# Performance work log

Measured on AMD Instinct MI355X. Metric: run time of the kernel, lower is better.

Reference implementation:

```python
"""Hybrid bidirectional encoder trunk (1 layer) applied to two request groups with shared weights.

Inputs:  x_prompt (BATCH, SEQ, D_MODEL), x_sample (DEC_BATCH, DEC_SEQ, D_MODEL), plus weights.
Outputs: (y_prompt (BATCH, SEQ, D_MODEL), y_sample (DEC_BATCH, DEC_SEQ, D_MODEL)).

Per layer: RMSNorm -> one combined input projection whose columns feed
  branch A: bidirectional S5 diagonal complex state-space layer (associative scan) + GLU to D_MODEL,
  branch B: bidirectional HGRN2 gated linear recurrence with state expansion (chunkwise) + per-head RMSNorm,
            swish output gate, projection to D_MODEL,
  per-channel sigmoid gates (from the same projection) merge the two branches, one output projection,
  residual add; RMSNorm -> PEER product-key single-neuron expert retrieval -> residual add.
Final RMSNorm. 16 learned meta tokens are prepended and dropped from the outputs.
"""
import math
import jax, jax.numpy as jnp
from jax import lax
import numpy as np

D_MODEL = 1024
BATCH = 1
SEQ = 16384
DEPTH = 1
DEC_BATCH = 2
DEC_SEQ = 16384

N_META = 16
EPS = 1e-6
S5_WIDTH = D_MODEL // 2
S5_GROUP = 16
S5_GROUPS = S5_WIDTH // S5_GROUP
S5_STATE = 64
S5_DT_MIN = 0.001
S5_DT_MAX = 0.1
HG_WIDTH = D_MODEL // 2
HG_HEAD_DIM = 128
HG_HEADS = HG_WIDTH // HG_HEAD_DIM
HG_CHUNK = 64
HG_PAD = HG_CHUNK - N_META
PEER_HEADS = 8
PEER_KEYS = 128
PEER_EXPERTS = PEER_KEYS * PEER_KEYS
PEER_QDIM = 256
PEER_HALF = PEER_QDIM // 2
PEER_TOPK = 16
PEER_BLOCK = 256
IN_SIZES = (S5_WIDTH, HG_WIDTH, HG_WIDTH, HG_WIDTH, HG_WIDTH, HG_WIDTH, D_MODEL, D_MODEL)
IN_COLS = S5_WIDTH + 5 * HG_WIDTH + 2 * D_MODEL


def rmsnorm(x, g):
    xf = x.astype(jnp.float32)
    y = xf * lax.rsqrt(jnp.mean(xf * xf, axis=-1, keepdims=True) + EPS) * g.astype(jnp.float32)
    return y.astype(x.dtype)


def _s5_combine(e1, e2):
    a1, b1 = e1
    a2, b2 = e2
    return a1 * a2, a2 * b1 + b2


def s5_mixer(u, lam_re, lam_im, log_step, b_re, b_im, c_re, c_im, d_skip):
    bsz, t, _ = u.shape
    f32 = jnp.float32
    uf = u.astype(f32).reshape(bsz, t, S5_GROUPS, S5_GROUP)
    bu = lax.complex(jnp.einsum('gnc,btgc->btgn', b_re.astype(f32), uf),
                     jnp.einsum('gnc,btgc->btgn', b_im.astype(f32), uf))
    state = None
    for direction in (0, 1):
        lam = lax.complex(lam_re[direction].astype(f32), lam_im[direction].astype(f32))
        step = jnp.exp(log_step[direction].astype(f32))[:, None]
        lam_bar = jnp.exp(lam * step)
        x_in = bu * ((lam_bar - 1.0) / lam)
        a = jnp.broadcast_to(lam_bar, x_in.shape)
        _, xs = lax.associative_scan(_s5_combine, (a, x_in), axis=1, reverse=(direction == 1))
        state = xs if state is None else state + xs
    c_mat = lax.complex(c_re.astype(f32), c_im.astype(f32))
    y = jnp.real(jnp.einsum('gcn,btgn->btgc', c_mat, state)).reshape(bsz, t, S5_WIDTH)
    y = y + d_skip.astype(f32) * u.astype(f32)
    return y.astype(u.dtype)


def hgrn2_chunked(q, log_f, k, v):
    bsz, t, h, dk = q.shape
    dv = v.shape[-1]
    n = t // HG_CHUNK

    def to_chunks(z):
        return z.reshape(bsz, n, HG_CHUNK, h, z.shape[-1]).transpose(1, 0, 3, 2, 4)

    qc, gc, kc, vc = to_chunks(q), to_chunks(log_f), to_chunks(k), to_chunks(v)
    b = jnp.cumsum(gc, axis=3)
    b_last = b[:, :, :, -1:, :]
    q_dec = qc * jnp.exp(b)
    k_inv = kc * jnp.exp(-b)
    k_end = kc * jnp.exp(b_last - b)
    mask = jnp.tril(jnp.ones((HG_CHUNK, HG_CHUNK), dtype=bool))
    scores = jnp.where(mask, jnp.einsum('nbhtd,nbhsd->nbhts', q_dec, k_inv), 0.0)
    o_intra = jnp.einsum('nbhts,nbhsv->nbhtv', scores, vc)
    chunk_kv = jnp.einsum('nbhsd,nbhsv->nbhdv', k_end, vc)
    decay = jnp.exp(b_last[:, :, :, 0, :])

    def step(s_prev, xs):
        q_d, dec, kv = xs
        o = jnp.einsum('bhtd,bhdv->bhtv', q_d, s_prev)
        return dec[..., None] * s_prev + kv, o

    s0 = jnp.zeros((bsz, h, dk, dv), jnp.float32)
    _, o_inter = lax.scan(step, s0, (q_dec, decay, chunk_kv))
    o = o_intra + o_inter
    return o.transpose(1, 0, 3, 2, 4).reshape(bsz, t, h, dv)


def hgrn2_mixer(q_pre, f_fwd, f_bwd, i_in, lb, norm_g):
    bsz, t, _ = q_pre.shape

    def heads(z):
        return z.astype(jnp.float32).reshape(bsz, t, HG_HEADS, HG_HEAD_DIM)

    def pad(z):
        return jnp.pad(z, ((0, 0), (HG_PAD, 0), (0, 0), (0, 0)))

    def flip(z):
        return jnp.flip(z, axis=1)

    q = pad(jax.nn.silu(heads(q_pre)))
    v = pad(heads(i_in))
    lbh = lb.astype(jnp.float32).reshape(HG_HEADS, HG_HEAD_DIM)
    o = None
    for direction, f_pre in enumerate((f_fwd, f_bwd)):
        g = lbh + (1.0 - lbh) * jax.nn.sigmoid(heads(f_pre))
        log_f = pad(jnp.log(g))
        k = pad(1.0 - g)
        if direction == 0:
            od = hgrn2_chunked(q, log_f, k, v)
        else:
            od = flip(hgrn2_chunked(flip(q), flip(log_f), flip(k), flip(v)))
        o = od if o is None else o + od
    o = o[:, HG_PAD:]
    o = o * lax.rsqrt(jnp.mean(o * o, axis=-1, keepdims=True) + EPS)
    return o.reshape(bsz, t, HG_WIDTH) * norm_g.astype(jnp.float32)


def peer(h, w_q, keys, u_tab, v_tab):
    bsz, t, d = h.shape
    flat = h.reshape(-1, d)
    n = flat.shape[0]
    nblk = -(-n // PEER_BLOCK)
    flat = jnp.pad(flat, ((0, nblk * PEER_BLOCK - n), (0, 0))).reshape(nblk, PEER_BLOCK, d)

    def block(hb):
        q = (hb @ w_q).reshape(PEER_BLOCK, PEER_HEADS, 2, PEER_HALF)
        s = jnp.einsum('nhpd,hpkd->nhpk', q, keys).astype(jnp.float32)
        s_top, i_top = lax.top_k(s, PEER_TOPK)
        cand = s_top[:, :, 0, :, None] + s_top[:, :, 1, None, :]
        c_top, c_idx = lax.top_k(cand.reshape(PEER_BLOCK, PEER_HEADS, PEER_TOPK * PEER_TOPK), PEER_TOPK)
        i1 = jnp.take_along_axis(i_top[:, :, 0], c_idx // PEER_TOPK, axis=-1)
        i2 = jnp.take_along_axis(i_top[:, :, 1], c_idx % PEER_TOPK, axis=-1)
        expert = i1 * PEER_KEYS + i2
        gate = jax.nn.softmax(c_top, axis=-1)
        act = jax.nn.gelu(jnp.einsum('nd,nhkd->nhk', hb, u_tab[expert]).astype(jnp.float32), approximate=False)
        return jnp.einsum('nhk,nhkd->nd', (gate * act).astype(hb.dtype), v_tab[expert])

    out = lax.map(block, flat).reshape(-1, d)[:n]
    return out.reshape(bsz, t, d)


def encoder(x, meta, norm1_g, w_in, s5_lam_re, s5_lam_im, s5_log_step, s5_b_re, s5_b_im,
            s5_c_re, s5_c_im, s5_d, w_glu, hg_lb, hg_norm_g, w_hg_out, w_out, norm2_g,
            peer_wq, peer_keys, peer_u, peer_v, final_g):
    bsz = x.shape[0]
    meta_b = jnp.broadcast_to(meta.astype(x.dtype)[None], (bsz, N_META, D_MODEL))
    hs = jnp.concatenate([meta_b, x], axis=1)
    lbs = jnp.cumsum(jax.nn.softmax(hg_lb.astype(jnp.float32), axis=0), axis=0)
    split_at = [int(c) for c in np.cumsum(IN_SIZES)[:-1]]
    for l in range(DEPTH):
        h = rmsnorm(hs, norm1_g[l])
        z = h @ w_in[l]
        u_s5, q_pre, f_fwd, f_bwd, i_in, o_gate, gate_a, gate_b = jnp.split(z, split_at, axis=-1)
        y_s5 = s5_mixer(u_s5, s5_lam_re[l], s5_lam_im[l], s5_log_step[l], s5_b_re[l], s5_b_im[l],
                        s5_c_re[l], s5_c_im[l], s5_d[l])
        ga, gb = jnp.split(jax.nn.gelu(y_s5, approximate=False) @ w_glu[l], 2, axis=-1)
        y_a = ga * jax.nn.sigmoid(gb)
        y_hg = hgrn2_mixer(q_pre, f_fwd, f_bwd, i_in, lbs[l], hg_norm_g[l]) * jax.nn.silu(o_gate.astype(jnp.float32))
        y_b = y_hg.astype(hs.dtype) @ w_hg_out[l]
        mixed = jax.nn.sigmoid(gate_a) * y_a + jax.nn.sigmoid(gate_b) * y_b
        hs = hs + mixed @ w_out[l]
        hs = hs + peer(rmsnorm(hs, norm2_g[l]), peer_wq[l], peer_keys[l], peer_u[l], peer_v[l])
    return rmsnorm(hs, final_g)[:, N_META:]


def setup_inputs(seed: int = 0) -> dict:
    key = jax.random.key(seed)
    ks = jax.random.split(key, 26)
    f32 = jnp.float32

    def nrm(k, shape, s):
        return jax.random.normal(k, shape, f32) * s

    lam_shape = (DEPTH, 2, S5_GROUPS, S5_STATE)
    n_idx = jnp.arange(S5_STATE, dtype=f32)
    log_lo, log_hi = math.log(S5_DT_MIN), math.log(S5_DT_MAX)
    return {
        "x_prompt": nrm(ks[0], (BATCH, SEQ, D_MODEL), 1.0),
        "x_sample": nrm(ks[1], (DEC_BATCH, DEC_SEQ, D_MODEL), 1.0),
        "meta": nrm(ks[2], (N_META, D_MODEL), 1.0),
        "norm1_g": 1.0 + nrm(ks[3], (DEPTH, D_MODEL), 0.01),
        "w_in": nrm(ks[4], (DEPTH, D_MODEL, IN_COLS), D_MODEL ** -0.5),
        "s5_lam_re": -0.5 + nrm(ks[5], lam_shape, 0.01),
        "s5_lam_im": math.pi * n_idx + nrm(ks[6], lam_shape, 0.01),
        "s5_log_step": log_lo + jax.random.uniform(ks[7], (DEPTH, 2, S5_GROUPS), f32) * (log_hi - log_lo),
        "s5_b_re": nrm(ks[8], (DEPTH, S5_GROUPS, S5_STATE, S5_GROUP), (2 * S5_GROUP) ** -0.5),
        "s5_b_im": nrm(ks[9], (DEPTH, S5_GROUPS, S5_STATE, S5_GROUP), (2 * S5_GROUP) ** -0.5),
        "s5_c_re": nrm(ks[10], (DEPTH, S5_GROUPS, S5_GROUP, S5_STATE), S5_STATE ** -0.5),
        "s5_c_im": nrm(ks[11], (DEPTH, S5_GROUPS, S5_GROUP, S5_STATE), S5_STATE ** -0.5),
        "s5_d": nrm(ks[12], (DEPTH, S5_WIDTH), 1.0),
        "w_glu": nrm(ks[13], (DEPTH, S5_WIDTH, 2 * D_MODEL), S5_WIDTH ** -0.5),
        "hg_lb": nrm(ks[14], (DEPTH + 1, HG_WIDTH), 0.1),
        "hg_norm_g": 1.0 + nrm(ks[15], (DEPTH, HG_WIDTH), 0.01),
        "w_hg_out": nrm(ks[16], (DEPTH, HG_WIDTH, D_MODEL), HG_WIDTH ** -0.5),
        "w_out": nrm(ks[17], (DEPTH, D_MODEL, D_MODEL), D_MODEL ** -0.5),
        "norm2_g": 1.0 + nrm(ks[18], (DEPTH, D_MODEL), 0.01),
        "peer_wq": nrm(ks[19], (DEPTH, D_MODEL, PEER_HEADS * PEER_QDIM), D_MODEL ** -0.5),
        "peer_keys": nrm(ks[20], (DEPTH, PEER_HEADS, 2, PEER_KEYS, PEER_HALF), PEER_HALF ** -0.5),
        "peer_u": nrm(ks[21], (DEPTH, PEER_EXPERTS, D_MODEL), D_MODEL ** -0.5),
        "peer_v": nrm(ks[22], (DEPTH, PEER_EXPERTS, D_MODEL), 0.2),
        "final_g": 1.0 + nrm(ks[23], (D_MODEL,), 0.01),
    }


def reference(x_prompt, x_sample, meta, norm1_g, w_in, s5_lam_re, s5_lam_im, s5_log_step, s5_b_re,
              s5_b_im, s5_c_re, s5_c_im, s5_d, w_glu, hg_lb, hg_norm_g, w_hg_out, w_out, norm2_g,
              peer_wq, peer_keys, peer_u, peer_v, final_g):
    y_prompt = encoder(x_prompt, meta, norm1_g, w_in, s5_lam_re, s5_lam_im, s5_log_step, s5_b_re,
                       s5_b_im, s5_c_re, s5_c_im, s5_d, w_glu, hg_lb, hg_norm_g, w_hg_out, w_out,
                       norm2_g, peer_wq, peer_keys, peer_u, peer_v, final_g)
    y_sample = encoder(x_sample, meta, norm1_g, w_in, s5_lam_re, s5_lam_im, s5_log_step, s5_b_re,
                       s5_b_im, s5_c_re, s5_c_im, s5_d, w_glu, hg_lb, hg_norm_g, w_hg_out, w_out,
                       norm2_g, peer_wq, peer_keys, peer_u, peer_v, final_g)
    return (y_prompt, y_sample)
```

## Files before the change

### kernel.hip

```cpp
#include <hip/hip_runtime.h>
#include <hip/hip_cooperative_groups.h>
#include <cstdio>
#include <cstdint>
#include <cmath>
namespace cg = cooperative_groups;

typedef unsigned short u16;
typedef __attribute__((ext_vector_type(8))) short bf16x8;
typedef __attribute__((ext_vector_type(16))) float f32x16;

#define MFMA32(a, b, c) __builtin_amdgcn_mfma_f32_32x32x16_bf16((a), (b), (c), 0, 0, 0)
#define ROWMAP(r, lane) (((r) & 3) + 8 * ((r) >> 2) + 4 * ((lane) >> 5))

constexpr int TP = 16448;
constexpr int NP = 3 * TP;
constexpr int NCH = 257;
constexpr int NCHT = 771;
constexpr int NR = 49152;
constexpr int ZLD = 2560;
constexpr int NTHR = 512;
constexpr int VSM = 64512;
constexpr int SMEM_BYTES = 2 * 256 * 136 * 2;

constexpr size_t OFF_WIN = 0;
constexpr size_t OFF_WGLU = OFF_WIN + 5120ull * 1024 * 2;
constexpr size_t OFF_WHG = OFF_WGLU + 2048ull * 512 * 2;
constexpr size_t OFF_WOUT = OFF_WHG + 1024ull * 512 * 2;
constexpr size_t OFF_WQ = OFF_WOUT + 1024ull * 1024 * 2;
constexpr size_t OFF_KEYS = OFF_WQ + 2048ull * 1024 * 2;
constexpr size_t OFF_H = OFF_KEYS + 16ull * 128 * 128 * 2;
constexpr size_t OFF_ZA = OFF_H + (size_t)NP * 1024 * 2;
constexpr size_t OFF_KV = OFF_ZA + (size_t)NP * 2560 * 2;
constexpr size_t OFF_DEC = OFF_KV + 8ull * 257 * 16384 * 2;
constexpr size_t OFF_YHG = OFF_DEC + 8ull * 257 * 128 * 4;
constexpr size_t OFF_CNT = OFF_YHG + (size_t)NP * 512 * 2;
constexpr size_t OFF_RSS = OFF_CNT + 256;
constexpr size_t WS_TOTAL = OFF_RSS + (size_t)NR * 16;
constexpr size_t O2_PW = 0;
constexpr size_t O2_COEF = O2_PW + 32ull * 2 * 65 * 64 * 8;
constexpr size_t O2_KTAB = O2_COEF + 32ull * 2 * 64 * 8;
constexpr size_t O2_MCAT = O2_KTAB + 32ull * 2 * 64 * 256 * 4;
constexpr size_t O2_QM = O2_MCAT + 32ull * 1024 * 1280 * 2;
constexpr size_t O2_E = O2_QM + 32ull * 256 * 1024 * 2;
constexpr size_t O2_CARRY = O2_E + 32ull * 771 * 256 * 4;
constexpr size_t O2_YS5 = O2_CARRY + 32ull * 771 * 256 * 2;
constexpr size_t O2_TOTAL = O2_YS5 + (size_t)NP * 512 * 2;
static_assert(WS_TOTAL <= 536870912ull, "ws too big");
static_assert(O2_TOTAL <= 201326592ull, "out scratch too big");

struct Params {
  const float* in[24];
  float* out;
  char* ws;
};


__device__ __forceinline__ int tid_() { int v = threadIdx.x; asm volatile("" : "+v"(v)); return v; }
__device__ __forceinline__ int bid_() { int v = blockIdx.x; asm volatile("" : "+s"(v)); return v; }
#define IDX_DECL const int tidx_ = tid_(); const int bidx_ = bid_(); (void)tidx_; (void)bidx_;
typedef __attribute__((ext_vector_type(2))) __bf16 bf16v2_t;
typedef __attribute__((ext_vector_type(2))) float f32v2_t;
__device__ __forceinline__ u16 f2bf(float f) { return __builtin_bit_cast(u16, (__bf16)f); }
__device__ __forceinline__ float bf2f(u16 h) { return __uint_as_float(((unsigned)h) << 16); }
__device__ __forceinline__ unsigned pack2(float a, float b) { f32v2_t v = {a, b}; return __builtin_bit_cast(unsigned, __builtin_convertvector(v, bf16v2_t)); }
__device__ __forceinline__ float lo2f(unsigned u) { return __uint_as_float(u << 16); }
__device__ __forceinline__ float hi2f(unsigned u) { return __uint_as_float(u & 0xFFFF0000u); }
__device__ __forceinline__ float sigm(float x) { return __builtin_amdgcn_rcpf(1.f + __expf(-x)); }
__device__ __forceinline__ float silu(float x) { return x * __builtin_amdgcn_rcpf(1.f + __expf(-x)); }
__device__ __forceinline__ float gelu(float x) {
  const float a = fabsf(x) * 0.70710678118654752f;
  const float t = __builtin_amdgcn_rcpf(1.f + 0.3275911f * a);
  const float poly = t * (0.254829592f + t * (-0.284496736f + t * (1.421413741f + t * (-1.453152027f + t * 1.061405429f))));
  const float q = poly * __expf(-a * a);
  return 0.5f * x * ((x >= 0.f) ? (2.f - q) : q);
}
__device__ __forceinline__ const float* xrow(const Params& p, int r) {
  return (r < 16384) ? (p.in[0] + (size_t)r * 1024) : (p.in[1] + (size_t)(r - 16384) * 1024);
}
__device__ __forceinline__ float wsum(float v) {
  v += __shfl_xor(v, 1); v += __shfl_xor(v, 2); v += __shfl_xor(v, 4);
  v += __shfl_xor(v, 8); v += __shfl_xor(v, 16); v += __shfl_xor(v, 32);
  return v;
}
__device__ __forceinline__ void ins16(float (&a)[16], float v) {
#pragma unroll
  for (int j = 0; j < 16; j++) { float hi = fmaxf(a[j], v); v = fminf(a[j], v); a[j] = hi; }
}
__device__ __forceinline__ uint4 zero4() { return make_uint4(0u, 0u, 0u, 0u); }


__device__ __forceinline__ bool xcd_tile(int it, int MT, int NT, int& mt, int& nt) {
  IDX_DECL
  constexpr int MH = 4;
  const int x = bidx_ & 7, lb = bidx_ >> 3, nb = gridDim.x >> 3;
  const int L = lb + it * nb;
  const int per = NT * MH;
  const int jr = L / per, q = L - jr * per;
  const int r = x + 8 * jr;
  mt = r * MH + (q % MH); nt = q / MH;
  return r * MH < MT;
}

template <class LA, class LB>
__device__ __forceinline__ void gemm_main(f32x16 (&acc)[2][2], const int K, LA la, LB lb, char* smem, const int tid) {
  u16* sA = (u16*)smem;
  u16* sB = sA + 128 * 72;
  const int lane = tid & 63, w = tid >> 6, wm = w >> 1, wn = w & 1;
#pragma unroll
  for (int i = 0; i < 2; i++)
#pragma unroll
    for (int j = 0; j < 2; j++)
#pragma unroll
      for (int r = 0; r < 16; r++) acc[i][j][r] = 0.f;
  uint4 ra[4], rb[4];
#pragma unroll
  for (int i = 0; i < 4; i++) {
    const int id = tid + 256 * i;
    ra[i] = la(id >> 3, (id & 7) * 8);
    rb[i] = lb(id >> 3, (id & 7) * 8);
  }
  for (int k0 = 0; k0 < K; k0 += 64) {
    __syncthreads();
#pragma unroll
    for (int i = 0; i < 4; i++) {
      const int id = tid + 256 * i;
      const int r = id >> 3, kc = (id & 7) * 8;
      *(uint4*)&sA[r * 72 + kc] = ra[i];
      *(uint4*)&sB[r * 72 + kc] = rb[i];
    }
    __syncthreads();
    if (k0 + 64 < K) {
#pragma unroll
      for (int i = 0; i < 4; i++) {
        const int id = tid + 256 * i;
        ra[i] = la(id >> 3, k0 + 64 + (id & 7) * 8);
        rb[i] = lb(id >> 3, k0 + 64 + (id & 7) * 8);
      }
    }
#pragma unroll
    for (int kk = 0; kk < 4; kk++) {
      const int ko = kk * 16 + 8 * (lane >> 5);
      const bf16x8 a0 = *(const bf16x8*)&sA[(64 * wm + (lane & 31)) * 72 + ko];
      const bf16x8 a1 = *(const bf16x8*)&sA[(64 * wm + 32 + (lane & 31)) * 72 + ko];
      const bf16x8 b0 = *(const bf16x8*)&sB[(64 * wn + (lane & 31)) * 72 + ko];
      const bf16x8 b1 = *(const bf16x8*)&sB[(64 * wn + 32 + (lane & 31)) * 72 + ko];
      acc[0][0] = MFMA32(a0, b0, acc[0][0]);
      acc[0][1] = MFMA32(a0, b1, acc[0][1]);
      acc[1][0] = MFMA32(a1, b0, acc[1][0]);
      acc[1][1] = MFMA32(a1, b1, acc[1][1]);
    }
  }
}


typedef __attribute__((ext_vector_type(4))) float f32x4;
__device__ __forceinline__ int lds_byte(int r, int c) {
  const int st = (r >> 4) * 2 + (c >> 5), ob = (r & 15) * 64 + (c & 31) * 2;
  return st * 1024 + (ob ^ (((ob >> 9) & 1) << 5));
}
__device__ __forceinline__ void stage_rc(int b, int& R, int& C) {
  const int st = b >> 10, sb = b & 1023, swz = sb ^ (((sb >> 9) & 1) << 5);
  R = (st >> 1) * 16 + (swz >> 6);
  C = (st & 1) * 32 + ((swz & 63) >> 1);
}
#define WAIT_V0() asm volatile("s_waitcnt vmcnt(0)" ::: "memory")
template <class PA, class PB>
__device__ __forceinline__ void gemm512(f32x4 (&acc)[8][4], const int K, PA pa, PB pb, char* smem, const int tid) {
  constexpr int TILE_B = 256 * 64 * 2, STAGE_B = 2 * TILE_B;
  const int wid = tid >> 6, lane = tid & 63, wr = wid >> 2, wc = wid & 3, fr = lane & 15, fq = lane >> 4;
  int sR[4], sC[4];
#pragma unroll
  for (int i = 0; i < 4; i++) stage_rc(wid * 1024 + i * 8192 + lane * 16, sR[i], sC[i]);
#pragma unroll
  for (int m = 0; m < 8; m++)
#pragma unroll
    for (int n = 0; n < 4; n++) { acc[m][n][0] = 0.f; acc[m][n][1] = 0.f; acc[m][n][2] = 0.f; acc[m][n][3] = 0.f; }
#define GLDS_STAGE(buf, kt)                                                                                   \
  _Pragma("unroll") for (int i = 0; i < 4; i++) {                                                             \
    __builtin_amdgcn_global_load_lds((const unsigned*)pa(sR[i], (kt) * 64 + sC[i]),                           \
                                     (unsigned*)(smem + (buf) * STAGE_B + wid * 1024 + i * 8192), 16, 0, 0);  \
    __builtin_amdgcn_global_load_lds((const unsigned*)pb(sR[i], (kt) * 64 + sC[i]),                           \
                                     (unsigned*)(smem + (buf) * STAGE_B + TILE_B + wid * 1024 + i * 8192), 16, 0, 0); \
  }
  __syncthreads();
  GLDS_STAGE(0, 0)
  WAIT_V0();
  __syncthreads();
  const int nt = K >> 6;
  for (int t = 0; t < nt; t++) {
    const int cur = t & 1;
    if (t + 1 < nt) { GLDS_STAGE(cur ^ 1, t + 1) }
    const char* sa = smem + cur * STAGE_B;
    const char* sb = sa + TILE_B;
#pragma unroll
    for (int ks = 0; ks < 2; ks++) {
      bf16x8 At[8], Bf[4];
#pragma unroll
      for (int m = 0; m < 8; m++) At[m] = *(const bf16x8*)(sa + lds_byte(wr * 128 + m * 16 + fr, ks * 32 + fq * 8));
#pragma unroll
// ... 292 lines not shown
          z.w = pack2((1.f - sigm(a1.z - b1.z)) * sigm(-lo2f(z.w)), (1.f - sigm(a1.w - b1.w)) * sigm(-hi2f(z.w)));
        }
        if (gm < NP) *(uint4*)(Z + (size_t)gm * ZLD + n0 + c8) = z;
      }
    } else {
      if (n0 < 512) {
#pragma unroll 2
        for (int q = 0; q < 16; q++) {
          const int id = te + 512 * q, row = id >> 5, c8 = (id & 31) * 8;
          uint4 z = *(const uint4*)&Ct[row * 264 + c8];
          z = MAP8(z, silu);
          uint4* dst = (uint4*)(YHG + (size_t)(m0 + row) * 512 + n0 + c8);
          *dst = mul8(*dst, z);
        }
      } else {
#pragma unroll 2
        for (int q = 0; q < 16; q++) {
          const int id = te + 512 * q, row = id >> 5, c8 = (id & 31) * 8;
          uint4 z = *(const uint4*)&Ct[row * 264 + c8];
          z = MAP8(z, sigm);
          *(uint4*)(Z + (size_t)(m0 + row) * 2048 + (n0 - 512) + c8) = z;
        }
      }
    }
#undef MAP8
  }
}

__device__ __forceinline__ void ph_s5_mpart(const Params& p) {
  IDX_DECL
  const float* KT = (const float*)((char*)p.out + O2_KTAB);
  u16* MC = (u16*)((char*)p.out + O2_MCAT);
  const float* dsk = p.in[12];
  for (int it = bidx_ * NTHR + tidx_; it < 32 * 1024 * 64; it += gridDim.x * NTHR) {
    const int s = it & 63, nrow = (it >> 6) & 1023, g = it >> 16;
    const int t = nrow >> 4, c = nrow & 15;
    float v[16];
#pragma unroll
    for (int q = 0; q < 16; q++) v[q] = 0.f;
    if (t >= s) {
      const float4* kf = (const float4*)(KT + ((size_t)(((g * 2 + 0) * 64 + (t - s)) * 16 + c)) * 16);
#pragma unroll
      for (int q = 0; q < 4; q++) { const float4 x = kf[q]; v[4 * q] += x.x; v[4 * q + 1] += x.y; v[4 * q + 2] += x.z; v[4 * q + 3] += x.w; }
    }
    if (s >= t) {
      const float4* kb = (const float4*)(KT + ((size_t)(((g * 2 + 1) * 64 + (s - t)) * 16 + c)) * 16);
#pragma unroll
      for (int q = 0; q < 4; q++) { const float4 x = kb[q]; v[4 * q] += x.x; v[4 * q + 1] += x.y; v[4 * q + 2] += x.z; v[4 * q + 3] += x.w; }
    }
    if (t == s) {
      const float dd = dsk[g * 16 + c];
#pragma unroll
      for (int q = 0; q < 16; q++) v[q] += (q == c) ? dd : 0.f;
    }
    uint4 o0, o1;
    o0.x = pack2(v[0], v[1]); o0.y = pack2(v[2], v[3]); o0.z = pack2(v[4], v[5]); o0.w = pack2(v[6], v[7]);
    o1.x = pack2(v[8], v[9]); o1.y = pack2(v[10], v[11]); o1.z = pack2(v[12], v[13]); o1.w = pack2(v[14], v[15]);
    uint4* dst = (uint4*)(MC + ((size_t)(g * 1024 + nrow)) * 1280 + s * 16);
    dst[0] = o0; dst[1] = o1;
  }
}

__device__ __forceinline__ void ph_s5_egemm(const Params& p, char* smem) {
  IDX_DECL
  const u16* ZA = (const u16*)(p.ws + OFF_ZA);
  const u16* QM = (const u16*)((char*)p.out + O2_QM);
  float* E = (float*)((char*)p.out + O2_E);
  const int tid = tidx_;
  for (int tile = bidx_; tile < 32 * 4; tile += gridDim.x) {
    const int g = tile >> 2, mt = tile & 3;
    const int m0 = mt * 256;
    f32x4 acc[8][4];
    const u16* Ab = ZA + (size_t)m0 * 64 * ZLD + g * 16;
    const u16* Bb = QM + (size_t)g * 256 * 1024;
    auto pa = [&](int r, int k) -> const u16* { return Ab + ((size_t)(r * 64 + (k >> 4)) * ZLD + (k & 15)); };
    auto pb = [&](int r, int k) -> const u16* { return Bb + (r * 1024 + k); };
    gemm512(acc, 1024, pa, pb, smem, tid);
    EPI_DECL
#pragma unroll
    for (int m = 0; m < 8; m++)
#pragma unroll
      for (int n = 0; n < 4; n++)
#pragma unroll
        for (int j = 0; j < 4; j++) {
          const int mm = m0 + 128 * ewr + 16 * m + 4 * efq + j;
          const int nn = 64 * ewc + 16 * n + efr;
          if (mm < NCHT) E[((size_t)(g * NCHT + mm)) * 256 + nn] = acc[m][n][j];
        }
  }
}

__device__ __forceinline__ void ph_s5_carry(const Params& p) {
  IDX_DECL
  const float2* PW = (const float2*)((char*)p.out + O2_PW);
  const float* E = (const float*)((char*)p.out + O2_E);
  u16* CY = (u16*)((char*)p.out + O2_CARRY);
  for (int it = bidx_ * NTHR + tidx_; it < 3 * 32 * 2 * 64; it += gridDim.x * NTHR) {
    const int n = it & 63, dir = (it >> 6) & 1, g = (it >> 7) & 31, seq = it >> 12;
    const float2 a = PW[((g * 2 + dir) * 65 + 64) * 64 + n];
    const size_t base = ((size_t)(g * NCHT + seq * NCH)) * 256 + dir * 128 + n;
    float cr = 0.f, ci = 0.f;
    for (int c0 = 0; c0 < 256; c0 += 32) {
      float er[32], ei[32];
#pragma unroll
      for (int j = 0; j < 32; j++) {
        const int c = dir ? 256 - (c0 + j) : c0 + j;
        er[j] = E[base + (size_t)c * 256]; ei[j] = E[base + (size_t)c * 256 + 64];
      }
#pragma unroll
      for (int j = 0; j < 32; j++) {
        const int c = dir ? 256 - (c0 + j) : c0 + j;
        CY[base + (size_t)c * 256] = f2bf(cr); CY[base + (size_t)c * 256 + 64] = f2bf(ci);
        const float nr = a.x * cr - a.y * ci + er[j], ni = a.x * ci + a.y * cr + ei[j];
        cr = nr; ci = ni;
      }
    }
    const int c = dir ? 0 : 256;
    CY[base + (size_t)c * 256] = f2bf(cr); CY[base + (size_t)c * 256 + 64] = f2bf(ci);
  }
}

__device__ __forceinline__ void ph_s5_final(const Params& p, char* smem) {
  IDX_DECL
  const u16* ZA = (const u16*)(p.ws + OFF_ZA);
  const u16* MC = (const u16*)((char*)p.out + O2_MCAT);
  const u16* CY = (const u16*)((char*)p.out + O2_CARRY);
  u16* YS = (u16*)((char*)p.out + O2_YS5);
  const int tid = tidx_;
  u16* Ct = (u16*)smem;
  for (int tile = bidx_; tile < 32 * 3 * 4; tile += gridDim.x) {
    const int nt = tile & 3, seq = (tile >> 2) % 3, g = tile / 12;
    const int mbase = seq * NCH + 1, n0 = nt * 256;
    f32x4 acc[8][4];
    const u16* Au = ZA + (size_t)mbase * 64 * ZLD + g * 16;
    const u16* Ac = CY + ((size_t)(g * NCHT + mbase)) * 256;
    const u16* Bb = MC + ((size_t)(g * 1024 + n0)) * 1280;
    auto pa = [&](int r, int k) -> const u16* {
      return (k < 1024) ? (Au + ((size_t)(r * 64 + (k >> 4)) * ZLD + (k & 15))) : (Ac + (r * 256 + (k - 1024)));
    };
    auto pb = [&](int r, int k) -> const u16* { return Bb + (r * 1280 + k); };
    gemm512(acc, 1280, pa, pb, smem, tid);
    EPI_DECL
    STAGE512(Ct, gelu(v_))
    __syncthreads();
#pragma unroll 4
    for (int q = 0; q < 16; q++) {
      const int id = te + 512 * q, row = id >> 5, c8 = (id & 31) * 8;
      const int m = mbase + row, n = n0 + c8;
      *(uint4*)(YS + ((size_t)m * 64 + (n >> 4)) * 512 + g * 16 + (n & 15)) = *(const uint4*)&Ct[row * 264 + c8];
    }
  }
}

__device__ __forceinline__ void ph_h1(const Params& p, int seq, char* smem0) {
  IDX_DECL
  char* smem = smem0 + (tidx_ >> 8) * VSM;
  u16* VT = (u16*)smem;
  u16* KT = VT + 128 * 72;
  float* tot = (float*)(KT + 128 * 72);
  const u16* ZA = (const u16*)(p.ws + OFF_ZA);
  u16* KV = (u16*)(p.ws + OFF_KV);
  float* DEC = (float*)(p.ws + OFF_DEC);
  const int tid = tidx_ & 255, lane = tid & 63, w = tid >> 6, d = tid & 127, hf = tid >> 7;
  const int vbid = bidx_ * 2 + (tidx_ >> 8), vgrid = gridDim.x * 2;
  for (int tile0 = 0; tile0 < 256 * 8; tile0 += vgrid) {
    const int tile = min(tile0 + vbid, 256 * 8 - 1);
    const int hd = tile & 7, h = hd >> 1, dir = hd & 1;
    const int c = (tile >> 3) + dir;
    const size_t row0 = (size_t)seq * TP + c * 64 + hf * 32;
    const u16* kp = ZA + row0 * ZLD + 1024 + dir * 512 + h * 128 + d;
    const u16* vp = ZA + row0 * ZLD + 2048 + h * 128 + d;
    float kv[32], vv[32];
    float t = 0.f;
#pragma unroll
    for (int s = 0; s < 32; s++) { kv[s] = bf2f(kp[(size_t)s * ZLD]); vv[s] = bf2f(vp[(size_t)s * ZLD]); }
#pragma unroll
    for (int s = 0; s < 32; s++) t += __logf(1.f - kv[s]);
    __syncthreads();
    tot[hf * 128 + d] = t;
#pragma unroll
    for (int s8 = 0; s8 < 4; s8++) {
      uint4 o;
      o.x = pack2(vv[s8 * 8 + 0], vv[s8 * 8 + 1]); o.y = pack2(vv[s8 * 8 + 2], vv[s8 * 8 + 3]);
      o.z = pack2(vv[s8 * 8 + 4], vv[s8 * 8 + 5]); o.w = pack2(vv[s8 * 8 + 6], vv[s8 * 8 + 7]);
      *(uint4*)&VT[d * 72 + hf * 32 + s8 * 8] = o;
    }
    __syncthreads();
    const float other = tot[(hf ^ 1) * 128 + d];
    if (dir == 0) {
      float run = (hf == 0) ? other : 0.f;
#pragma unroll
      for (int s = 31; s >= 0; s--) { const float lg = __logf(1.f - kv[s]); kv[s] = kv[s] * __expf(run); run += lg; }
    } else {
      float run = (hf == 1) ? other : 0.f;
#pragma unroll
      for (int s = 0; s < 32; s++) { const float lg = __logf(1.f - kv[s]); kv[s] = kv[s] * __expf(run); run += lg; }
    }
#pragma unroll
    for (int s8 = 0; s8 < 4; s8++) {
      uint4 o;
      o.x = pack2(kv[s8 * 8 + 0], kv[s8 * 8 + 1]); o.y = pack2(kv[s8 * 8 + 2], kv[s8 * 8 + 3]);
      o.z = pack2(kv[s8 * 8 + 4], kv[s8 * 8 + 5]); o.w = pack2(kv[s8 * 8 + 6], kv[s8 * 8 + 7]);
      *(uint4*)&KT[d * 72 + hf * 32 + s8 * 8] = o;
    }
    if (hf == 0) DEC[(hd * NCH + c) * 128 + d] = __expf(t + other);
    __syncthreads();
    f32x16 acc[4];
#pragma unroll
    for (int j = 0; j < 4; j++)
#pragma unroll
      for (int r = 0; r < 16; r++) acc[j][r] = 0.f;
#pragma unroll
    for (int kk = 0; kk < 4; kk++) {
      const int ko = kk * 16 + 8 * (lane >> 5);
      const bf16x8 a = *(const bf16x8*)&VT[(32 * w + (lane & 31)) * 72 + ko];
#pragma unroll
      for (int j = 0; j < 4; j++) {
        const bf16x8 b = *(const bf16x8*)&KT[(32 * j + (lane & 31)) * 72 + ko];
        acc[j] = MFMA32(a, b, acc[j]);
      }
    }
    u16* dst = KV + ((size_t)(hd * NCH + c)) * 16384;
#pragma unroll
    for (int j = 0; j < 4; j++)
#pragma unroll
      for (int r = 0; r < 16; r++) {
        const int v = 32 * w + ROWMAP(r, lane), dd = 32 * j + (lane & 31);
        dst[v * 128 + dd] = f2bf(acc[j][r]);
      }
  }
}

__device__ __forceinline__ void ph_h2(const Params& p) {
  IDX_DECL
  u16* KV = (u16*)(p.ws + OFF_KV);
  const float* DEC = (const float*)(p.ws + OFF_DEC);
  for (int e = bidx_ * NTHR + tidx_; e < 8 * 16384; e += gridDim.x * NTHR) {
    const int hd = e >> 14, vd = e & 16383, d = vd & 127, dir = hd & 1;
    u16* base = KV + (size_t)hd * NCH * 16384 + vd;
    const float* dec = DEC + hd * NCH * 128 + d;
    float S = 0.f;
    for (int c0 = 0; c0 < 256; c0 += 32) {
      float kv[32], dc[32];
#pragma unroll
      for (int j = 0; j < 32; j++) {
        const int c = dir ? 256 - (c0 + j) : c0 + j;
        kv[j] = bf2f(base[(size_t)c * 16384]); dc[j] = dec[c * 128];
      }
#pragma unroll
      for (int j = 0; j < 32; j++) {
        const int c = dir ? 256 - (c0 + j) : c0 + j;
        base[(size_t)c * 16384] = f2bf(S);
        S = dc[j] * S + kv[j];
      }
    }
    const int c = dir ? 0 : 256;
    base[(size_t)c * 16384] = f2bf(S);
  }
}

__device__ __forceinline__ void ph_h3(const Params& p, int seq, char* smem0) {
  IDX_DECL
  char* smem = smem0 + (tidx_ >> 8) * VSM;
  u16* Qt = (u16*)smem;
  u16* Kt = Qt + 64 * 136;
  u16* VT = Kt + 64 * 136;
  u16* At = VT + 128 * 72;
  float* tot = (float*)(At + 64 * 72);
  float* part = tot + 256;
  const u16* ZA = (const u16*)(p.ws + OFF_ZA);
  const u16* KV = (const u16*)(p.ws + OFF_KV);
  u16* YHG = (u16*)(p.ws + OFF_YHG);
  const float* ng = p.in[15];
  const int tid = tidx_ & 255, lane = tid & 63, w = tid >> 6, d = tid & 127, hf = tid >> 7;
  const int wm2 = w >> 1, wn2 = w & 1;
  const int vbid = bidx_ * 2 + (tidx_ >> 8), vgrid = gridDim.x * 2;
  for (int tile0 = 0; tile0 < 256 * 4; tile0 += vgrid) {
    const int tile = min(tile0 + vbid, 256 * 4 - 1);
    const int c = (tile >> 2) + 1, h = tile & 3;
    const size_t row0 = (size_t)seq * TP + c * 64;
    f32x16 o[2];
#pragma unroll
    for (int i = 0; i < 2; i++)
#pragma unroll
      for (int r = 0; r < 16; r++) o[i][r] = 0.f;
    for (int dir = 0; dir < 2; dir++) {
      const int hd = h * 2 + dir;
      const u16* kp = ZA + (row0 + hf * 32) * ZLD + 1024 + dir * 512 + h * 128 + d;
      const u16* qp = ZA + (row0 + hf * 32) * ZLD + 512 + h * 128 + d;
      const u16* vp = ZA + (row0 + hf * 32) * ZLD + 2048 + h * 128 + d;
      float t = 0.f;
#pragma unroll
      for (int s = 0; s < 32; s++) t += __logf(1.f - bf2f(kp[(size_t)s * ZLD]));
      __syncthreads();
      tot[hf * 128 + d] = t;
      if (dir == 0) {
#pragma unroll 2
        for (int s8 = 0; s8 < 4; s8++) {
          float vv[8];
#pragma unroll
          for (int q = 0; q < 8; q++) vv[q] = bf2f(vp[(size_t)(s8 * 8 + q) * ZLD]);
          uint4 o4;
          o4.x = pack2(vv[0], vv[1]); o4.y = pack2(vv[2], vv[3]); o4.z = pack2(vv[4], vv[5]); o4.w = pack2(vv[6], vv[7]);
          *(uint4*)&VT[d * 72 + hf * 32 + s8 * 8] = o4;
        }
      }
      __syncthreads();
      const float other = tot[(hf ^ 1) * 128 + d];
      if (dir == 0) {
        float run = hf ? other : 0.f;
#pragma unroll 1
        for (int sb = 0; sb < 32; sb += 8) {
          float kk_[8], qq_[8];
#pragma unroll
          for (int q = 0; q < 8; q++) { kk_[q] = bf2f(kp[(size_t)(sb + q) * ZLD]); qq_[q] = bf2f(qp[(size_t)(sb + q) * ZLD]); }
#pragma unroll
          for (int q = 0; q < 8; q++) {
            run += __logf(1.f - kk_[q]);
            Qt[(hf * 32 + sb + q) * 136 + d] = f2bf(qq_[q] * __expf(run));
            Kt[(hf * 32 + sb + q) * 136 + d] = f2bf(kk_[q] * __expf(fminf(-run, 80.f)));
          }
        }
      } else {
        float run = hf ? 0.f : other;
#pragma unroll 1
        for (int sb = 24; sb >= 0; sb -= 8) {
          float kk_[8], qq_[8];
#pragma unroll
          for (int q = 0; q < 8; q++) { kk_[q] = bf2f(kp[(size_t)(sb + q) * ZLD]); qq_[q] = bf2f(qp[(size_t)(sb + q) * ZLD]); }
#pragma unroll
          for (int q = 7; q >= 0; q--) {
            run += __logf(1.f - kk_[q]);
            Qt[(hf * 32 + sb + q) * 136 + d] = f2bf(qq_[q] * __expf(run));
            Kt[(hf * 32 + sb + q) * 136 + d] = f2bf(kk_[q] * __expf(fminf(-run, 80.f)));
          }
        }
      }
      __syncthreads();
      f32x16 sc;
#pragma unroll
      for (int r = 0; r < 16; r++) sc[r] = 0.f;
#pragma unroll
      for (int kk = 0; kk < 8; kk++) {
        const int ko = kk * 16 + 8 * (lane >> 5);
        const bf16x8 a = *(const bf16x8*)&Qt[(32 * wm2 + (lane & 31)) * 136 + ko];
        const bf16x8 b = *(const bf16x8*)&Kt[(32 * wn2 + (lane & 31)) * 136 + ko];
        sc = MFMA32(a, b, sc);
      }
#pragma unroll
      for (int r = 0; r < 16; r++) {
        const int tt = 32 * wm2 + ROWMAP(r, lane), ss = 32 * wn2 + (lane & 31);
        const bool keep = dir ? (ss >= tt) : (ss <= tt);
        At[tt * 72 + ss] = f2bf(keep ? sc[r] : 0.f);
      }
      __syncthreads();
#pragma unroll
      for (int kk = 0; kk < 4; kk++) {
        const int ko = kk * 16 + 8 * (lane >> 5);
        const bf16x8 b = *(const bf16x8*)&VT[(32 * w + (lane & 31)) * 72 + ko];
#pragma unroll
        for (int i = 0; i < 2; i++) {
          const bf16x8 a = *(const bf16x8*)&At[(32 * i + (lane & 31)) * 72 + ko];
          o[i] = MFMA32(a, b, o[i]);
        }
      }
      const u16* Sp = KV + ((size_t)(hd * NCH + c)) * 16384 + (32 * w + (lane & 31)) * 128;
#pragma unroll
      for (int kk = 0; kk < 8; kk++) {
        const int ko = kk * 16 + 8 * (lane >> 5);
        const bf16x8 b = *(const bf16x8*)(Sp + ko);
#pragma unroll
        for (int i = 0; i < 2; i++) {
          const bf16x8 a = *(const bf16x8*)&Qt[(32 * i + (lane & 31)) * 136 + ko];
          o[i] = MFMA32(a, b, o[i]);
        }
      }
    }
#pragma unroll
    for (int i = 0; i < 2; i++)
#pragma unroll
      for (int r = 0; r < 16; r++) {
        float s2 = o[i][r] * o[i][r];
        s2 += __shfl_xor(s2, 1); s2 += __shfl_xor(s2, 2); s2 += __shfl_xor(s2, 4);
        s2 += __shfl_xor(s2, 8); s2 += __shfl_xor(s2, 16);
        if ((lane & 31) == 0) part[w * 64 + 32 * i + ROWMAP(r, lane)] = s2;
      }
    __syncthreads();
    const int vcol = h * 128 + 32 * w + (lane & 31);
    const float gn = ng[vcol];
#pragma unroll
    for (int i = 0; i < 2; i++)
#pragma unroll
      for (int r = 0; r < 16; r++) {
        const int tt = 32 * i + ROWMAP(r, lane);
        const float ms = (part[tt] + part[64 + tt] + part[128 + tt] + part[192 + tt]) * (1.f / 128.f);
        YHG[(row0 + tt) * 512 + vcol] = f2bf(o[i][r] * rsqrtf(ms + 1e-6f) * gn);
      }
  }
}

__device__ __forceinline__ void ph_g2(const Params& p, char* smem) {
  IDX_DECL
  const u16* A = (const u16*)((char*)p.out + O2_YS5);
  const u16* W = (const u16*)(p.ws + OFF_WGLU);
  const u16* ZB = (const u16*)(p.ws + OFF_ZA);
  u16* MIX = (u16*)(p.ws + OFF_H);
  const int tid = tidx_;
  u16* Ct = (u16*)smem;
  for (int tile = bidx_; tile < (NR / 256) * 8; tile += gridDim.x) {
    const int mt = tile >> 3, nt = tile & 7;
    const int m0 = prow(mt * 256), n0 = nt * 256;
    f32x4 acc[8][4];
    const u16* Ab = A + (size_t)m0 * 512;
    const u16* Bb = W + (size_t)n0 * 512;
    auto pa = [&](int r, int k) -> const u16* { return Ab + (r * 512 + k); };
    auto pb = [&](int r, int k) -> const u16* { return Bb + (r * 512 + k); };
    gemm512(acc, 512, pa, pb, smem, tid);
    EPI_DECL
    STAGE512(Ct, v_)
    __syncthreads();
    const int cb = n0 >> 1;
#pragma unroll 2
    for (int q = 0; q < 8; q++) {
      const int id = te + 512 * q, row = id >> 4, oc = (id & 15) * 8;
      const size_t gm = (size_t)(m0 + row);
      const u16* cp = &Ct[row * 264 + (oc >> 4) * 32 + (oc & 15)];
      const uint4 ga = *(const uint4*)cp, gb = *(const uint4*)(cp + 16);
      const uint4 sg = *(const uint4*)(ZB + gm * 2048 + cb + oc);
      uint4 o;
      o.x = pack2(lo2f(sg.x) * lo2f(ga.x) * sigm(lo2f(gb.x)), hi2f(sg.x) * hi2f(ga.x) * sigm(hi2f(gb.x)));
      o.y = pack2(lo2f(sg.y) * lo2f(ga.y) * sigm(lo2f(gb.y)), hi2f(sg.y) * hi2f(ga.y) * sigm(hi2f(gb.y)));
// ... 346 lines not shown
  for (;;) {
    unsigned g0 = 0;
    if (lane == 0) g0 = atomicAdd(cnt, 1u);
    const int grp = (int)__builtin_amdgcn_readfirstlane(g0);
    if (grp >= NR / 4) break;
    const int base = grp * 4;
    wave_sync();
    if (lane < 32) {
      const int tk = lane >> 3, hh = lane & 7;
      const int token = base + tk;
      const float* t1 = TK + ((size_t)token * 16 + hh * 2) * 16;
      const float* t2 = t1 + 16;
      float s1[16], s2[16];
#pragma unroll
      for (int q = 0; q < 4; q++) {
        const float4 x = ((const float4*)t1)[q], y = ((const float4*)t2)[q];
        s1[4 * q] = x.x; s1[4 * q + 1] = x.y; s1[4 * q + 2] = x.z; s1[4 * q + 3] = x.w;
        s2[4 * q] = y.x; s2[4 * q + 1] = y.y; s2[4 * q + 2] = y.z; s2[4 * q + 3] = y.w;
      }
      float a[16];
#pragma unroll
      for (int i = 0; i < 16; i++) a[i] = -INFINITY;
#pragma unroll
      for (int i = 0; i < 16; i++)
#pragma unroll
        for (int j = 0; j < 16; j++)
          if ((i + 1) * (j + 1) <= 16) {
            const float sum = s1[i] + s2[j];
            const unsigned u = (__float_as_uint(sum) & ~255u) | (unsigned)(255 - (i * 16 + j));
            ins16(a, __uint_as_float(u));
          }
      float e[16], den = 0.f;
#pragma unroll
      for (int r = 0; r < 16; r++) { e[r] = __expf(a[r] - a[0]); den += e[r]; }
      const float inv = 1.f / den;
#pragma unroll
      for (int r = 0; r < 16; r++) {
        const int code = 255 - (int)(__float_as_uint(a[r]) & 255u);
        const int i1 = 127 - (int)(__float_as_uint(t1[code >> 4]) & 127u);
        const int i2 = 127 - (int)(__float_as_uint(t2[code & 15]) & 127u);
        sel_e[tk * 128 + hh * 16 + r] = i1 * 128 + i2;
        sel_g[tk * 128 + hh * 16 + r] = e[r] * inv;
      }
    }
    wave_sync();
#pragma unroll 1
    for (int tk = 0; tk < 4; tk++) {
      const int token = base + tk;
      const int* se = sel_e + tk * 128;
      const float* sg = sel_g + tk * 128;
      const float4 r4 = ((const float4*)(p.ws + OFF_RSS))[token];
      const float rstd = rsqrtf(((r4.x + r4.y) + (r4.z + r4.w)) * (1.f / 1024.f) + 1e-6f);
      float hr[16];
      {
        const uint4 h0 = ((const uint4*)(H2 + (size_t)token * 1024))[2 * lane];
        const uint4 h1 = ((const uint4*)(H2 + (size_t)token * 1024))[2 * lane + 1];
        hr[0] = lo2f(h0.x); hr[1] = hi2f(h0.x); hr[2] = lo2f(h0.y); hr[3] = hi2f(h0.y);
        hr[4] = lo2f(h0.z); hr[5] = hi2f(h0.z); hr[6] = lo2f(h0.w); hr[7] = hi2f(h0.w);
        hr[8] = lo2f(h1.x); hr[9] = hi2f(h1.x); hr[10] = lo2f(h1.y); hr[11] = hi2f(h1.y);
        hr[12] = lo2f(h1.z); hr[13] = hi2f(h1.z); hr[14] = lo2f(h1.w); hr[15] = hi2f(h1.w);
      }
      float acc[16];
#pragma unroll
      for (int q = 0; q < 16; q++) acc[q] = 0.f;
#pragma unroll 1
      for (int sb = 0; sb < 16; sb++) {
        uint4 ua[8], va[8];
#pragma unroll
        for (int j = 0; j < 8; j++) {
          const int id = se[sb * 8 + j];
          ua[j] = ((const uint4*)(U8 + (size_t)id * 1024))[lane];
        }
#pragma unroll
        for (int j = 0; j < 8; j++) {
          const int id = se[sb * 8 + j];
          va[j] = ((const uint4*)(V8 + (size_t)id * 1024))[lane];
        }
        const int myid = se[sb * 8 + (lane & 7)];
        const float su = SU[myid], sv = SV[myid];
        float pr[8];
#pragma unroll
        for (int j = 0; j < 8; j++) pr[j] = dot16_fp8(ua[j], hr, 0.f);
        float q4[4], r2[2];
#pragma unroll
        for (int i = 0; i < 4; i++) q4[i] = (b0 ? pr[2 * i + 1] : pr[2 * i]) + __shfl_xor(b0 ? pr[2 * i] : pr[2 * i + 1], 1);
#pragma unroll
        for (int i = 0; i < 2; i++) r2[i] = (b1 ? q4[2 * i + 1] : q4[2 * i]) + __shfl_xor(b1 ? q4[2 * i] : q4[2 * i + 1], 2);
        float s = (b2 ? r2[1] : r2[0]) + __shfl_xor(b2 ? r2[0] : r2[1], 4);
        s += __shfl_xor(s, 8); s += __shfl_xor(s, 16); s += __shfl_xor(s, 32);
        const float wgt = sg[sb * 8 + (lane & 7)] * gelu(s * su * rstd) * sv;
#pragma unroll
        for (int j = 0; j < 8; j++) {
          const float wj = __uint_as_float(__builtin_amdgcn_readlane(__float_as_uint(wgt), j));
          fma16_fp8(acc, va[j], wj);
        }
      }
      float* orow = p.out + (size_t)token * 1024;
      const float4 x0 = ((const float4*)orow)[4 * lane], x1 = ((const float4*)orow)[4 * lane + 1];
      const float4 x2 = ((const float4*)orow)[4 * lane + 2], x3 = ((const float4*)orow)[4 * lane + 3];
      acc[0] += x0.x; acc[1] += x0.y; acc[2] += x0.z; acc[3] += x0.w;
      acc[4] += x1.x; acc[5] += x1.y; acc[6] += x1.z; acc[7] += x1.w;
      acc[8] += x2.x; acc[9] += x2.y; acc[10] += x2.z; acc[11] += x2.w;
      acc[12] += x3.x; acc[13] += x3.y; acc[14] += x3.z; acc[15] += x3.w;
      float ss = 0.f;
#pragma unroll
      for (int q = 0; q < 16; q++) ss += acc[q] * acc[q];
      ss = wsum(ss);
      const float rs = rsqrtf(ss * (1.f / 1024.f) + 1e-6f);
      ((float4*)orow)[4 * lane] = make_float4(acc[0] * rs * fg0.x, acc[1] * rs * fg0.y, acc[2] * rs * fg0.z, acc[3] * rs * fg0.w);
      ((float4*)orow)[4 * lane + 1] = make_float4(acc[4] * rs * fg1.x, acc[5] * rs * fg1.y, acc[6] * rs * fg1.z, acc[7] * rs * fg1.w);
      ((float4*)orow)[4 * lane + 2] = make_float4(acc[8] * rs * fg2.x, acc[9] * rs * fg2.y, acc[10] * rs * fg2.z, acc[11] * rs * fg2.w);
      ((float4*)orow)[4 * lane + 3] = make_float4(acc[12] * rs * fg3.x, acc[13] * rs * fg3.y, acc[14] * rs * fg3.z, acc[15] * rs * fg3.w);
    }
  }
}


__device__ __forceinline__ void gbar(unsigned* cnt, unsigned target) {
  asm volatile("s_waitcnt vmcnt(0)" ::: "memory");
  __syncthreads();
  if (threadIdx.x == 0) {
    __threadfence();
    asm volatile("s_waitcnt vmcnt(0)" ::: "memory");
    __hip_atomic_fetch_add(cnt, 1u, __ATOMIC_RELAXED, __HIP_MEMORY_SCOPE_AGENT);
    while (__hip_atomic_load(cnt, __ATOMIC_RELAXED, __HIP_MEMORY_SCOPE_AGENT) < target) { }
    __threadfence();
    asm volatile("s_waitcnt vmcnt(0)" ::: "memory");
  }
  __syncthreads();
}

__global__ void __launch_bounds__(512, 2) mega(Params p) {
  IDX_DECL
  cg::grid_group grid = cg::this_grid();
  unsigned* gcnt = (unsigned*)(p.ws + OFF_CNT) + 32;
  unsigned gk = 0;
  extern __shared__ __attribute__((aligned(1024))) char smem[];

  if (bidx_ == 0 && tidx_ < 64) ((unsigned*)(p.ws + OFF_CNT))[tidx_] = 0u;
  tconv(p.in[4], (u16*)(p.ws + OFF_WIN), 1024, 5120, false);
  tconv(p.in[13], (u16*)(p.ws + OFF_WGLU), 512, 2048, true);
  tconv(p.in[16], (u16*)(p.ws + OFF_WHG), 512, 1024, false);
  tconv(p.in[17], (u16*)(p.ws + OFF_WOUT), 1024, 1024, false);
  tconv(p.in[19], (u16*)(p.ws + OFF_WQ), 1024, 2048, false);
  pconv(p.in[20], (u16*)(p.ws + OFF_KEYS), 16ull * 128 * 128);
  ph_norm1(p);
  ph_s5_pw(p);
  grid.sync();
  ph_s5_tabs(p);
  ph_g1(p, 0, smem);
  gbar(gcnt, (++gk) * gridDim.x);
  ph_s5_mpart(p);
  ph_s5_egemm(p, smem);
  ph_h1(p, 0, smem);
  gbar(gcnt, (++gk) * gridDim.x);
  ph_s5_carry(p);
  ph_h2(p);
  gbar(gcnt, (++gk) * gridDim.x);
  ph_s5_final(p, smem);
  ph_h3(p, 0, smem);
  gbar(gcnt, (++gk) * gridDim.x);
  for (int seq = 1; seq < 3; seq++) {
    ph_h1(p, seq, smem);
    gbar(gcnt, (++gk) * gridDim.x);
    ph_h2(p);
    gbar(gcnt, (++gk) * gridDim.x);
    ph_h3(p, seq, smem);
    gbar(gcnt, (++gk) * gridDim.x);
  }
  ph_g1(p, 1, smem);
  conv_fp8(p.in[21], (unsigned char*)(p.ws + OFF_KV), (float*)(p.ws + OFF_KV + 2 * 16384ull * 1024));
  conv_fp8(p.in[22], (unsigned char*)(p.ws + OFF_KV) + 16384ull * 1024, (float*)(p.ws + OFF_KV + 2 * 16384ull * 1024) + 16384);
  gbar(gcnt, (++gk) * gridDim.x);
  ph_g23(p, smem);
  gbar(gcnt, (++gk) * gridDim.x);
  ph_g4(p, smem);
  gbar(gcnt, (++gk) * gridDim.x);
  ph_peer_q(p, smem);
  gbar(gcnt, (++gk) * gridDim.x);
  ph_peer_final(p, smem);
}

extern "C" void kernel_launch(void* const* d_in, const int* in_sizes, int n_in,
                              void* d_out, int out_size, void* d_ws, size_t ws_size,
                              hipStream_t stream) {
  static int grid_blocks = 0;
  if (!grid_blocks) {
    int dev = 0, cus = 0, per_cu = 0;
    (void)hipGetDevice(&dev);
    (void)hipDeviceGetAttribute(&cus, hipDeviceAttributeMultiprocessorCount, dev);
    (void)hipFuncSetAttribute((const void*)mega, hipFuncAttributeMaxDynamicSharedMemorySize, SMEM_BYTES);
    (void)hipOccupancyMaxActiveBlocksPerMultiprocessor(&per_cu, mega, NTHR, SMEM_BYTES);
    if (per_cu > 1) per_cu = 1;
    if (per_cu < 1) per_cu = 1;
    grid_blocks = cus * per_cu;
  }
  Params p{};
  for (int i = 0; i < 24; i++) p.in[i] = (const float*)d_in[i];
  p.out = (float*)d_out;
  p.ws = (char*)d_ws;
  void* args[] = {&p};
  hipError_t e = hipLaunchCooperativeKernel((void*)mega, dim3(grid_blocks), dim3(NTHR), args, SMEM_BYTES, stream);
  if (e != hipSuccess) fprintf(stderr, "cooperative launch failed: %s (grid %d)\n", hipGetErrorString(e), grid_blocks);
}
```

Before: 4.371 ms.

## Batch HGRN2 chunk phases for sequences 1 and 2 and pair-vectorize carry scan

Sequences 1 and 2 of the HGRN2 chunkwise recurrence now run their h1/h2/h3 phases together in one pass each. A second KV/decay buffer is placed in unused output scratch so both sequences have their own state. This removes six grid barriers in favour of three and gives each phase twice as many tiles to spread across the grid. The carry scan in h2 now processes two adjacent channels per thread using 32-bit loads and stores, which halves its thread count and widens memory accesses. The risk is that the scratch overlay in the output buffer could collide with later writers.

```diff
diff --git a/kernel.hip b/kernel.hip
--- a/kernel.hip
+++ b/kernel.hip
@@ -45,6 +45,9 @@
 constexpr size_t O2_CARRY = O2_E + 32ull * 771 * 256 * 4;
 constexpr size_t O2_YS5 = O2_CARRY + 32ull * 771 * 256 * 2;
 constexpr size_t O2_TOTAL = O2_YS5 + (size_t)NP * 512 * 2;
+constexpr size_t O3_KV2 = 0;
+constexpr size_t O3_DEC2 = O3_KV2 + 8ull * 257 * 16384 * 2;
+static_assert(O3_DEC2 + 8ull * 257 * 128 * 4 <= O2_YS5, "KV2 overlaps YS5");
 static_assert(WS_TOTAL <= 536870912ull, "ws too big");
 static_assert(O2_TOTAL <= 201326592ull, "out scratch too big");
 
@@ -643,19 +646,20 @@
   }
 }
 
-__device__ __forceinline__ void ph_h1(const Params& p, int seq, char* smem0) {
+__device__ __forceinline__ void ph_h1(const Params& p, int seq0, int nseq, char* smem0) {
   IDX_DECL
   char* smem = smem0 + (tidx_ >> 8) * VSM;
   u16* VT = (u16*)smem;
   u16* KT = VT + 128 * 72;
   float* tot = (float*)(KT + 128 * 72);
   const u16* ZA = (const u16*)(p.ws + OFF_ZA);
-  u16* KV = (u16*)(p.ws + OFF_KV);
-  float* DEC = (float*)(p.ws + OFF_DEC);
   const int tid = tidx_ & 255, lane = tid & 63, w = tid >> 6, d = tid & 127, hf = tid >> 7;
   const int vbid = bidx_ * 2 + (tidx_ >> 8), vgrid = gridDim.x * 2;
-  for (int tile0 = 0; tile0 < 256 * 8; tile0 += vgrid) {
-    const int tile = min(tile0 + vbid, 256 * 8 - 1);
+  for (int tile0 = 0; tile0 < nseq * 2048; tile0 += vgrid) {
+    const int tileg = min(tile0 + vbid, nseq * 2048 - 1);
+    const int sl = tileg >> 11, tile = tileg & 2047, seq = seq0 + sl;
+    u16* KV = sl ? (u16*)((char*)p.out + O3_KV2) : (u16*)(p.ws + OFF_KV);
+    float* DEC = sl ? (float*)((char*)p.out + O3_DEC2) : (float*)(p.ws + OFF_DEC);
     const int hd = tile & 7, h = hd >> 1, dir = hd & 1;
     const int c = (tile >> 3) + dir;
     const size_t row0 = (size_t)seq * TP + c * 64 + hf * 32;
@@ -722,35 +726,37 @@
   }
 }
 
-__device__ __forceinline__ void ph_h2(const Params& p) {
-  IDX_DECL
-  u16* KV = (u16*)(p.ws + OFF_KV);
-  const float* DEC = (const float*)(p.ws + OFF_DEC);
-  for (int e = bidx_ * NTHR + tidx_; e < 8 * 16384; e += gridDim.x * NTHR) {
-    const int hd = e >> 14, vd = e & 16383, d = vd & 127, dir = hd & 1;
-    u16* base = KV + (size_t)hd * NCH * 16384 + vd;
+__device__ __forceinline__ void ph_h2(const Params& p, int nseq) {
+  IDX_DECL
+  for (int e = bidx_ * NTHR + tidx_; e < nseq * 8 * 8192; e += gridDim.x * NTHR) {
+    const int sl = e >> 16, el = e & 65535;
+    u16* KV = sl ? (u16*)((char*)p.out + O3_KV2) : (u16*)(p.ws + OFF_KV);
+    const float* DEC = sl ? (const float*)((char*)p.out + O3_DEC2) : (const float*)(p.ws + OFF_DEC);
+    const int hd = el >> 13, vd = (el & 8191) * 2, d = vd & 127, dir = hd & 1;
+    unsigned* base = (unsigned*)(KV + (size_t)hd * NCH * 16384 + vd);
     const float* dec = DEC + hd * NCH * 128 + d;
-    float S = 0.f;
+    float S0 = 0.f, S1 = 0.f;
     for (int c0 = 0; c0 < 256; c0 += 32) {
-      float kv[32], dc[32];
+      unsigned kv[32]; float2 dc[32];
 #pragma unroll
       for (int j = 0; j < 32; j++) {
         const int c = dir ? 256 - (c0 + j) : c0 + j;
-        kv[j] = bf2f(base[(size_t)c * 16384]); dc[j] = dec[c * 128];
+        kv[j] = base[(size_t)c * 8192]; dc[j] = *(const float2*)(dec + c * 128);
       }
 #pragma unroll
       for (int j = 0; j < 32; j++) {
         const int c = dir ? 256 - (c0 + j) : c0 + j;
-        base[(size_t)c * 16384] = f2bf(S);
-        S = dc[j] * S + kv[j];
+        base[(size_t)c * 8192] = pack2(S0, S1);
+        S0 = dc[j].x * S0 + lo2f(kv[j]);
+        S1 = dc[j].y * S1 + hi2f(kv[j]);
       }
     }
     const int c = dir ? 0 : 256;
-    base[(size_t)c * 16384] = f2bf(S);
-  }
-}
-
-__device__ __forceinline__ void ph_h3(const Params& p, int seq, char* smem0) {
+    base[(size_t)c * 8192] = pack2(S0, S1);
+  }
+}
+
+__device__ __forceinline__ void ph_h3(const Params& p, int seq0, int nseq, char* smem0) {
   IDX_DECL
   char* smem = smem0 + (tidx_ >> 8) * VSM;
   u16* Qt = (u16*)smem;
@@ -760,14 +766,15 @@
   float* tot = (float*)(At + 64 * 72);
   float* part = tot + 256;
   const u16* ZA = (const u16*)(p.ws + OFF_ZA);
-  const u16* KV = (const u16*)(p.ws + OFF_KV);
   u16* YHG = (u16*)(p.ws + OFF_YHG);
   const float* ng = p.in[15];
   const int tid = tidx_ & 255, lane = tid & 63, w = tid >> 6, d = tid & 127, hf = tid >> 7;
   const int wm2 = w >> 1, wn2 = w & 1;
   const int vbid = bidx_ * 2 + (tidx_ >> 8), vgrid = gridDim.x * 2;
-  for (int tile0 = 0; tile0 < 256 * 4; tile0 += vgrid) {
-    const int tile = min(tile0 + vbid, 256 * 4 - 1);
+  for (int tile0 = 0; tile0 < nseq * 1024; tile0 += vgrid) {
+    const int tileg = min(tile0 + vbid, nseq * 1024 - 1);
+    const int sl = tileg >> 10, tile = tileg & 1023, seq = seq0 + sl;
+    const u16* KV = sl ? (const u16*)((char*)p.out + O3_KV2) : (const u16*)(p.ws + OFF_KV);
     const int c = (tile >> 2) + 1, h = tile & 3;
     const size_t row0 = (size_t)seq * TP + c * 64;
     f32x16 o[2];
@@ -1420,22 +1427,20 @@
   gbar(gcnt, (++gk) * gridDim.x);
   ph_s5_mpart(p);
   ph_s5_egemm(p, smem);
-  ph_h1(p, 0, smem);
+  ph_h1(p, 0, 1, smem);
   gbar(gcnt, (++gk) * gridDim.x);
   ph_s5_carry(p);
-  ph_h2(p);
+  ph_h2(p, 1);
   gbar(gcnt, (++gk) * gridDim.x);
   ph_s5_final(p, smem);
-  ph_h3(p, 0, smem);
+  ph_h3(p, 0, 1, smem);
   gbar(gcnt, (++gk) * gridDim.x);
-  for (int seq = 1; seq < 3; seq++) {
-    ph_h1(p, seq, smem);
-    gbar(gcnt, (++gk) * gridDim.x);
-    ph_h2(p);
-    gbar(gcnt, (++gk) * gridDim.x);
-    ph_h3(p, seq, smem);
-    gbar(gcnt, (++gk) * gridDim.x);
-  }
+  ph_h1(p, 1, 2, smem);
+  gbar(gcnt, (++gk) * gridDim.x);
+  ph_h2(p, 2);
+  gbar(gcnt, (++gk) * gridDim.x);
+  ph_h3(p, 1, 2, smem);
+  gbar(gcnt, (++gk) * gridDim.x);
   ph_g1(p, 1, smem);
   conv_fp8(p.in[21], (unsigned char*)(p.ws + OFF_KV), (float*)(p.ws + OFF_KV + 2 * 16384ull * 1024));
   conv_fp8(p.in[22], (unsigned char*)(p.ws + OFF_KV) + 16384ull * 1024, (float*)(p.ws + OFF_KV + 2 * 16384ull * 1024) + 16384);
```

After: 4.334 ms. About the same (-0.9%).
